# Performance work log

Measured on AMD Instinct MI355X. Metric: run time of the kernel, lower is better.

The kernel has to match this reference:

```python
"""Hybrid parallel-branch decoder trunk: DEPTH layers, each with four gated token-mixing branches and a conv-gated MLP.

Per layer (pre-norm residual):
  h = RMSNorm(x)
  one combined input projection h @ W_in, columns partitioned among:
    A  forgetting attention (FoX): softmax(q.k/sqrt(d) + F_t - F_s), F = cumsum(log sigmoid(forget logits)), QK-norm
    B  Griffin recurrent branch: causal conv(4) -> RG-LRU (associative scan) * gelu(gate branch)
    C  stick-breaking attention: A[t,s] = sigmoid(z_ts) * prod_{s<j<t} (1 - sigmoid(z_tj)), strictly causal
    M  cross-attention into 256 memory tokens (4 heads, QK-norm)
    G  four per-channel merge gates
  each branch -> its own (W_i -> D_MODEL) projection; mixed = sum_i sigmoid(G_i) * branch_i
  x += mixed @ W_out
  x += W_down( silu(causal_conv3(RMSNorm(x) @ W_gate)) * (RMSNorm(x) @ W_val) )

Inputs:  x (BATCH, SEQ, D_MODEL) float32, mem (BATCH, 256, D_MODEL) float32, per-layer parameters stacked on a leading DEPTH axis.
Output:  (BATCH, SEQ, D_MODEL).
"""
import jax, jax.numpy as jnp
from jax import lax

D_MODEL = 1024
BATCH = 2
SEQ = 8192
DEPTH = 4

N_MEM = 256
HEAD_DIM = 64
FOX_HEADS = D_MODEL // HEAD_DIM
FOX_W = FOX_HEADS * HEAD_DIM
SB_HEADS = D_MODEL // HEAD_DIM
SB_W = SB_HEADS * HEAD_DIM
LRU_W = D_MODEL
LRU_BLOCKS = D_MODEL // HEAD_DIM
LRU_BW = LRU_W // LRU_BLOCKS
LRU_CONV = 4
LRU_C = 8.0
MEM_HEADS = 4
MEM_HD = D_MODEL // MEM_HEADS
MEM_W = MEM_HEADS * MEM_HD
N_BRANCH = 4
BRANCH_W = D_MODEL
D_FF = ((8 * D_MODEL // 3 + 255) // 256) * 256
FFN_CONV = 3
Q_BLOCK = 128
EPS = 1e-6
N_IN = 3 * FOX_W + FOX_HEADS + 2 * LRU_W + 3 * SB_W + MEM_W + N_BRANCH * D_MODEL


def _column_slices():
    widths = (("fox_q", FOX_W), ("fox_k", FOX_W), ("fox_v", FOX_W), ("fox_f", FOX_HEADS),
              ("lru_x", LRU_W), ("lru_g", LRU_W),
              ("sb_q", SB_W), ("sb_k", SB_W), ("sb_v", SB_W),
              ("mem_q", MEM_W), ("gates", N_BRANCH * D_MODEL))
    out, start = {}, 0
    for name, w in widths:
        out[name] = (start, start + w)
        start += w
    return out


def _rms(x, g):
    x32 = x.astype(jnp.float32)
    y = x32 * lax.rsqrt(jnp.mean(x32 * x32, axis=-1, keepdims=True) + EPS)
    return (y * g.astype(jnp.float32)).astype(x.dtype)


def _causal_dwconv(x, w, b):
    k, s = w.shape[0], x.shape[1]
    xp = jnp.pad(x, ((0, 0), (k - 1, 0), (0, 0)))
    out = b
    for i in range(k):
        out = out + xp[:, i:i + s] * w[i]
    return out


def _heads(t, n):
    b, s, _ = t.shape
    return t.reshape(b, s, n, -1).transpose(0, 2, 1, 3)


def _merge_heads(t):
    b, h, s, d = t.shape
    return t.transpose(0, 2, 1, 3).reshape(b, s, h * d)


def _fox_attention(q, k, v, log_f):
    b, h, s, d = q.shape
    nb = s // Q_BLOCK
    scale = d ** -0.5
    cum_f = jnp.cumsum(log_f, axis=-1)
    q_blk = q.reshape(b, h, nb, Q_BLOCK, d).transpose(2, 0, 1, 3, 4)
    f_blk = cum_f.reshape(b, h, nb, Q_BLOCK).transpose(2, 0, 1, 3)
    k_pos = jnp.arange(s)

    def block(args):
        qi, fi, bi = args
        q_pos = bi * Q_BLOCK + jnp.arange(Q_BLOCK)
        logits = jnp.einsum('bhqd,bhkd->bhqk', qi, k) * scale + (fi[..., :, None] - cum_f[..., None, :])
        logits = jnp.where(k_pos[None, :] <= q_pos[:, None], logits, -jnp.inf)
        p = jax.nn.softmax(logits, axis=-1)
        return jnp.einsum('bhqk,bhkd->bhqd', p, v)

    out = lax.map(block, (q_blk, f_blk, jnp.arange(nb)))
    return out.transpose(1, 2, 0, 3, 4).reshape(b, h, s, d)


def _stick_breaking_attention(q, k, v):
    b, h, s, d = q.shape
    nb = s // Q_BLOCK
    scale = d ** -0.5
    q_blk = q.reshape(b, h, nb, Q_BLOCK, d).transpose(2, 0, 1, 3, 4)
    k_pos = jnp.arange(s)

    def block(args):
        qi, bi = args
        q_pos = bi * Q_BLOCK + jnp.arange(Q_BLOCK)
        causal = k_pos[None, :] < q_pos[:, None]
        z = jnp.einsum('bhqd,bhkd->bhqk', qi, k) * scale
        log_1m_beta = jnp.where(causal, jax.nn.log_sigmoid(-z), 0.0)
        excl = lax.cumsum(log_1m_beta, axis=3, reverse=True) - log_1m_beta
        weights = jnp.where(causal, jnp.exp(jax.nn.log_sigmoid(z) + excl), 0.0)
        return jnp.einsum('bhqk,bhkd->bhqd', weights, v)

    out = lax.map(block, (q_blk, jnp.arange(nb)))
    return out.transpose(1, 2, 0, 3, 4).reshape(b, h, s, d)


def _mem_attention(q, k, v):
    scale = q.shape[-1] ** -0.5
    p = jax.nn.softmax(jnp.einsum('bhsd,bhmd->bhsm', q, k) * scale, axis=-1)
    return jnp.einsum('bhsm,bhmd->bhsd', p, v)


def _rg_lru_branch(x, gate, conv_w, conv_b, w_a, b_a, w_x, b_x, lam):
    b, s, w = x.shape
    xc = _causal_dwconv(x, conv_w, conv_b).astype(jnp.float32)
    xg = xc.reshape(b, s, LRU_BLOCKS, LRU_BW)
    r = jax.nn.sigmoid(jnp.einsum('bsnd,nde->bsne', xg, w_a).reshape(b, s, w) + b_a)
    i = jax.nn.sigmoid(jnp.einsum('bsnd,nde->bsne', xg, w_x).reshape(b, s, w) + b_x)
    log_a = -LRU_C * r * jax.nn.softplus(-lam)
    a = jnp.exp(log_a)
    u = jnp.sqrt(-jnp.expm1(2.0 * log_a)) * (i * xc)

    def combine(c1, c2):
        a1, h1 = c1
        a2, h2 = c2
        return a1 * a2, a2 * h1 + h2

    _, hs = lax.associative_scan(combine, (a, u), axis=1)
    return hs * jax.nn.gelu(gate.astype(jnp.float32))


def setup_inputs(seed: int = 0) -> dict:
    key = jax.random.key(seed)
    ks = jax.random.split(key, 32)
    f32 = jnp.float32

    def nrm(k, shape, scale):
        return jax.random.normal(k, shape, f32) * scale

    def gain(k, shape):
        return 1.0 + 0.02 * jax.random.normal(k, shape, f32)

    res_scale = (2 * DEPTH) ** -0.5
    u = jax.random.uniform(ks[12], (DEPTH, LRU_W), f32, 0.9, 0.999)
    sig = u ** (1.0 / LRU_C)
    lru_lambda = jnp.log(sig) - jnp.log1p(-sig)
    return {
        "x": nrm(ks[0], (BATCH, SEQ, D_MODEL), 1.0),
        "mem": nrm(ks[1], (BATCH, N_MEM, D_MODEL), 1.0),
        "attn_norm_g": gain(ks[2], (DEPTH, D_MODEL)),
        "mem_norm_g": gain(ks[3], (DEPTH, D_MODEL)),
        "w_in": nrm(ks[4], (DEPTH, D_MODEL, N_IN), D_MODEL ** -0.5),
        "b_forget": jax.random.uniform(ks[5], (DEPTH, FOX_HEADS), f32, 2.0, 6.0),
        "fox_q_norm_g": gain(ks[6], (DEPTH, HEAD_DIM)),
        "fox_k_norm_g": gain(ks[7], (DEPTH, HEAD_DIM)),
        "lru_conv_w": nrm(ks[8], (DEPTH, LRU_CONV, LRU_W), LRU_CONV ** -0.5),
        "lru_conv_b": nrm(ks[9], (DEPTH, LRU_W), 0.01),
        "lru_w_a": nrm(ks[10], (DEPTH, LRU_BLOCKS, LRU_BW, LRU_BW), LRU_BW ** -0.5),
        "lru_b_a": nrm(ks[11], (DEPTH, LRU_W), 0.01),
        "lru_w_x": nrm(ks[13], (DEPTH, LRU_BLOCKS, LRU_BW, LRU_BW), LRU_BW ** -0.5),
        "lru_b_x": nrm(ks[14], (DEPTH, LRU_W), 0.01),
        "lru_lambda": lru_lambda,
        "w_mem_kv": nrm(ks[15], (DEPTH, D_MODEL, 2 * MEM_W), D_MODEL ** -0.5),
        "mem_q_norm_g": gain(ks[16], (DEPTH, MEM_HD)),
        "mem_k_norm_g": gain(ks[17], (DEPTH, MEM_HD)),
        "b_gate": nrm(ks[18], (DEPTH, N_BRANCH, D_MODEL), 0.01),
        "w_branch": nrm(ks[19], (DEPTH, N_BRANCH, BRANCH_W, D_MODEL), BRANCH_W ** -0.5),
        "w_out": nrm(ks[20], (DEPTH, D_MODEL, D_MODEL), D_MODEL ** -0.5 * res_scale),
        "ffn_norm_g": gain(ks[21], (DEPTH, D_MODEL)),
        "w_up": nrm(ks[22], (DEPTH, D_MODEL, 2 * D_FF), D_MODEL ** -0.5),
        "ffn_conv_w": nrm(ks[23], (DEPTH, FFN_CONV, D_FF), FFN_CONV ** -0.5),
        "ffn_conv_b": nrm(ks[24], (DEPTH, D_FF), 0.01),
        "w_down": nrm(ks[25], (DEPTH, D_FF, D_MODEL), D_FF ** -0.5 * res_scale),
    }


def reference(x, mem, attn_norm_g, mem_norm_g, w_in, b_forget, fox_q_norm_g, fox_k_norm_g,
              lru_conv_w, lru_conv_b, lru_w_a, lru_b_a, lru_w_x, lru_b_x, lru_lambda,
              w_mem_kv, mem_q_norm_g, mem_k_norm_g, b_gate, w_branch, w_out,
              ffn_norm_g, w_up, ffn_conv_w, ffn_conv_b, w_down):
    f32 = jnp.float32
    cols = _column_slices()
    b, s, _ = x.shape
    for l in range(DEPTH):
        h = _rms(x, attn_norm_g[l])
        w_l = w_in[l]

        def proj(name):
            lo, hi = cols[name]
            return h @ w_l[:, lo:hi]

        fq = _rms(_heads(proj("fox_q"), FOX_HEADS), fox_q_norm_g[l]).astype(f32)
        fk = _rms(_heads(proj("fox_k"), FOX_HEADS), fox_k_norm_g[l]).astype(f32)
        fv = _heads(proj("fox_v"), FOX_HEADS).astype(f32)
        log_f = jax.nn.log_sigmoid(proj("fox_f").astype(f32) + b_forget[l]).transpose(0, 2, 1)
        y_fox = _merge_heads(_fox_attention(fq, fk, fv, log_f))

        y_lru = _rg_lru_branch(proj("lru_x"), proj("lru_g"), lru_conv_w[l], lru_conv_b[l],
                               lru_w_a[l], lru_b_a[l], lru_w_x[l], lru_b_x[l], lru_lambda[l])

        sq = _heads(proj("sb_q"), SB_HEADS).astype(f32)
        sk = _heads(proj("sb_k"), SB_HEADS).astype(f32)
        sv = _heads(proj("sb_v"), SB_HEADS).astype(f32)
        y_sb = _merge_heads(_stick_breaking_attention(sq, sk, sv))

        mem_n = _rms(mem, mem_norm_g[l])
        w_kv = w_mem_kv[l]
        mk = _rms(_heads(mem_n @ w_kv[:, :MEM_W], MEM_HEADS), mem_k_norm_g[l]).astype(f32)
        mv = _heads(mem_n @ w_kv[:, MEM_W:], MEM_HEADS).astype(f32)
        mq = _rms(_heads(proj("mem_q"), MEM_HEADS), mem_q_norm_g[l]).astype(f32)
        y_mem = _merge_heads(_mem_attention(mq, mk, mv))

        branches = jnp.stack([y_fox, y_lru, y_sb, y_mem], axis=2).astype(x.dtype)
        gates = jax.nn.sigmoid(proj("gates").reshape(b, s, N_BRANCH, D_MODEL) + b_gate[l])
        projected = jnp.einsum('bsnc,ncd->bsnd', branches, w_branch[l])
        mixed = jnp.sum(gates * projected, axis=2)
        x = x + mixed @ w_out[l]

        h2 = _rms(x, ffn_norm_g[l])
        w_u = w_up[l]
        gate_pre = _causal_dwconv(h2 @ w_u[:, :D_FF], ffn_conv_w[l], ffn_conv_b[l])
        val = h2 @ w_u[:, D_FF:]
        x = x + (jax.nn.silu(gate_pre) * val) @ w_down[l]
    return x
```

## Files before the change

kernel.hip:

```cpp
#include <hip/hip_runtime.h>
#include <cstdio>
#include <cstdint>
#include <hip/hip_cooperative_groups.h>

typedef unsigned short bf16_t;
constexpr int BATCH = 2, SEQ = 8192, DM = 1024, DEPTH = 4, T = BATCH * SEQ;
constexpr int NMEM = 256, NIN = 13328, DFF = 2816;
constexpr float EPS = 1e-6f;
constexpr float LOG2E = 1.4426950408889634f;
constexpr float C2 = 0.125f * LOG2E;
constexpr float SB_THR = -104.0f;

__device__ __forceinline__ float bf2f(bf16_t b) { return __uint_as_float(((unsigned)b) << 16); }
__device__ __forceinline__ bf16_t f2bf(float f) { unsigned u = __float_as_uint(f); return (bf16_t)((u + 0x7fffu + ((u >> 16) & 1u)) >> 16); }
__device__ __forceinline__ float bfr(float f) { return bf2f(f2bf(f)); }
__device__ __forceinline__ float wave_sum(float v) {
#pragma unroll
    for (int o = 1; o < 64; o <<= 1) v += __shfl_xor(v, o);
    return v;
}
__device__ __forceinline__ float softplusf(float x) { return fmaxf(x, 0.f) + log1pf(__expf(-fabsf(x))); }
__device__ __forceinline__ float logsigmoidf(float x) { return -softplusf(-x); }
__device__ __forceinline__ float sigmoidf_(float x) { return 1.f / (1.f + __expf(-x)); }
__device__ __forceinline__ float gelu_tanh(float x) { const float u = 0.7978845608028654f * (x + 0.044715f * x * x * x); return 0.5f * x * (1.f + tanhf(u)); }
// ... 835 lines not shown
                    *(u32x4*)(rowp + bj * 128) = w;
                    if (grp == 8) { ss += blo(w.x) * blo(w.x) + bhi(w.x) * bhi(w.x) + blo(w.y) * blo(w.y) + bhi(w.y) * bhi(w.y) + blo(w.z) * blo(w.z) + bhi(w.z) * bhi(w.z) + blo(w.w) * blo(w.w) + bhi(w.w) * bhi(w.w); } }
                if (grp == 8) { ss += __shfl_xor(ss, 16); ss += __shfl_xor(ss, 32); if (fq == 0) mqss[(size_t)row * 16 + (colt >> 8) * 4 + wc] = ss; } }
    } };
struct EpiBf16P { static constexpr bool PERM = true, AFTER_DRAIN = false; bf16_t* O; int ldc; int pad;
    __device__ __forceinline__ void operator()(const AccT& acc, const pg8::Unit& u, int wr, int wc, int fr, int fq) const {
        const int row0 = u.pm * 256 + wr * 64 + fr, col0 = u.pn * 256 + wc * 32 + 8 * fq;
#pragma unroll
        for (int ai = 0; ai < 2; ++ai)
#pragma unroll
            for (int m = 0; m < 4; ++m) { bf16_t* rowp = O + (size_t)(row0 + ai * 128 + m * 16) * ldc + col0;
#pragma unroll
                for (int bj = 0; bj < 2; ++bj) { const f32x4 v0 = acc[ai][bj][m][0], v1 = acc[ai][bj][m][1]; u32x4 w; w.x = pk2(v0[0], v0[1]); w.y = pk2(v0[2], v0[3]); w.z = pk2(v1[0], v1[1]); w.w = pk2(v1[2], v1[3]);
                    *(u32x4*)(rowp + bj * 128) = w; } }
    } };
struct EpiF32 { static constexpr bool PERM = false, AFTER_DRAIN = false; float* O; int ldc; int pad;
    __device__ __forceinline__ void operator()(const AccT& acc, const pg8::Unit& u, int wr, int wc, int fr, int fq) const {
        const int row0 = u.pm * 256 + wr * 64 + fr, col0 = u.pn * 256 + wc * 32 + 4 * fq;
#pragma unroll
        for (int ai = 0; ai < 2; ++ai)
#pragma unroll
            for (int m = 0; m < 4; ++m) { float* rowp = O + (size_t)(row0 + ai * 128 + m * 16) * ldc + col0;
#pragma unroll
                for (int bj = 0; bj < 2; ++bj)
#pragma unroll
                    for (int n = 0; n < 2; ++n) *(f32x4*)(rowp + bj * 128 + n * 16) = acc[ai][bj][m][n]; }
    } };
struct EpiResid { static constexpr bool PERM = false, AFTER_DRAIN = false; const float* base; float* out;
    __device__ __forceinline__ void operator()(const AccT& acc, const pg8::Unit& u, int wr, int wc, int fr, int fq) const {
        const int row0 = u.pm * 256 + wr * 64 + fr, col0 = u.pn * 256 + wc * 32 + 4 * fq;
#pragma unroll
        for (int ai = 0; ai < 2; ++ai)
#pragma unroll
            for (int m = 0; m < 4; ++m) { const size_t off = (size_t)(row0 + ai * 128 + m * 16) * DM + col0;
#pragma unroll
                for (int bj = 0; bj < 2; ++bj)
#pragma unroll
                    for (int n = 0; n < 2; ++n) { const f32x4 b = *(const f32x4*)(base + off + bj * 128 + n * 16); *(f32x4*)(out + off + bj * 128 + n * 16) = b + acc[ai][bj][m][n]; } }
    } };
struct EpiBranch { static constexpr bool PERM = true, AFTER_DRAIN = false; const bf16_t* G; const float* bg; float* MIXF; bf16_t* MIXED;
    __device__ __forceinline__ void operator()(const AccT& acc, const pg8::Unit& u, int wr, int wc, int fr, int fq) const {
        const int i = u.pn >> 2, row0 = u.pm * 256 + wr * 64 + fr, gcol0 = u.pn * 256 + wc * 32 + 8 * fq, mcol0 = (u.pn & 3) * 256 + wc * 32 + 8 * fq;
#pragma unroll
        for (int ai = 0; ai < 2; ++ai)
#pragma unroll
            for (int m = 0; m < 4; ++m) { const int row = row0 + ai * 128 + m * 16; const bf16_t* gp = G + (size_t)row * 4096 + gcol0; const size_t mo = (size_t)row * DM + mcol0;
#pragma unroll
                for (int bj = 0; bj < 2; ++bj) { const u32x4 gw = *(const u32x4*)(gp + bj * 128); const f32x4 b0 = *(const f32x4*)(bg + gcol0 + bj * 128), b1 = *(const f32x4*)(bg + gcol0 + bj * 128 + 4);
                    f32x4 v0 = acc[ai][bj][m][0], v1 = acc[ai][bj][m][1];
                    v0[0] *= fast_sigmoid(blo(gw.x) + b0[0]); v0[1] *= fast_sigmoid(bhi(gw.x) + b0[1]); v0[2] *= fast_sigmoid(blo(gw.y) + b0[2]); v0[3] *= fast_sigmoid(bhi(gw.y) + b0[3]);
                    v1[0] *= fast_sigmoid(blo(gw.z) + b1[0]); v1[1] *= fast_sigmoid(bhi(gw.z) + b1[1]); v1[2] *= fast_sigmoid(blo(gw.w) + b1[2]); v1[3] *= fast_sigmoid(bhi(gw.w) + b1[3]);
                    if (i > 0) { v0 += *(const f32x4*)(MIXF + mo + bj * 128); v1 += *(const f32x4*)(MIXF + mo + bj * 128 + 4); }
                    if (i < 3) { *(f32x4*)(MIXF + mo + bj * 128) = v0; *(f32x4*)(MIXF + mo + bj * 128 + 4) = v1; }
                    else { u32x4 w; w.x = pk2(v0[0], v0[1]); w.y = pk2(v0[2], v0[3]); w.z = pk2(v1[0], v1[1]); w.w = pk2(v1[2], v1[3]); *(u32x4*)(MIXED + mo + bj * 128) = w; } }
                asm volatile("" ::: "memory"); }
    } };
struct EpiSexp { static constexpr bool PERM = true, AFTER_DRAIN = false; bf16_t* E; const float* mqss; float* esum; const float* cb;
    __device__ __forceinline__ void operator()(const AccT& acc, const pg8::Unit& u, int wr, int wc, int fr, int fq) const {
        const int row0 = u.pm * 256 + wr * 64 + fr, col0 = u.pn * 256 + wc * 32 + 8 * fq; const float shift = cb[0];
#pragma unroll
        for (int ai = 0; ai < 2; ++ai)
#pragma unroll
            for (int m = 0; m < 4; ++m) { const int row = row0 + ai * 128 + m * 16; const f32x4 p = *(const f32x4*)(mqss + (size_t)row * 16 + u.pn * 4);
                const float sc = rsqrtf(((p[0] + p[1]) + (p[2] + p[3])) * (1.f / 256.f) + EPS) * (1.f / 16.f); bf16_t* rowp = E + (size_t)row * DM + col0; float sum = 0.f;
#pragma unroll
                for (int bj = 0; bj < 2; ++bj) { const f32x4 v0 = acc[ai][bj][m][0], v1 = acc[ai][bj][m][1]; u32x4 w;
                    w.x = pk2(__expf(v0[0] * sc - shift), __expf(v0[1] * sc - shift)); w.y = pk2(__expf(v0[2] * sc - shift), __expf(v0[3] * sc - shift));
                    w.z = pk2(__expf(v1[0] * sc - shift), __expf(v1[1] * sc - shift)); w.w = pk2(__expf(v1[2] * sc - shift), __expf(v1[3] * sc - shift));
                    *(u32x4*)(rowp + bj * 128) = w;
                    sum += (blo(w.x) + bhi(w.x)) + (blo(w.y) + bhi(w.y)) + (blo(w.z) + bhi(w.z)) + (blo(w.w) + bhi(w.w)); }
                sum += __shfl_xor(sum, 16); sum += __shfl_xor(sum, 32); if (fq == 0) esum[(size_t)row * 16 + u.pn * 4 + wc] = sum;
                asm volatile("" ::: "memory"); }
    } };
struct EpiMemPV { static constexpr bool PERM = true, AFTER_DRAIN = false; bf16_t* Y; const float* esum;
    __device__ __forceinline__ void operator()(const AccT& acc, const pg8::Unit& u, int wr, int wc, int fr, int fq) const {
        const int row0 = u.pm * 256 + wr * 64 + fr, col0 = u.pn * 256 + wc * 32 + 8 * fq;
#pragma unroll
        for (int ai = 0; ai < 2; ++ai)
#pragma unroll
            for (int m = 0; m < 4; ++m) { const int row = row0 + ai * 128 + m * 16; const f32x4 p = *(const f32x4*)(esum + (size_t)row * 16 + u.pn * 4);
                const float il = 1.f / ((p[0] + p[1]) + (p[2] + p[3])); bf16_t* rowp = Y + (size_t)row * DM + col0;
#pragma unroll
                for (int bj = 0; bj < 2; ++bj) { const f32x4 v0 = acc[ai][bj][m][0] * il, v1 = acc[ai][bj][m][1] * il; u32x4 w; w.x = pk2(v0[0], v0[1]); w.y = pk2(v0[2], v0[3]); w.z = pk2(v1[0], v1[1]); w.w = pk2(v1[2], v1[3]);
                    *(u32x4*)(rowp + bj * 128) = w; }
                asm volatile("" ::: "memory"); }
    } };

__device__ __forceinline__ void tr_item(const float* __restrict__ W, int ldw, bf16_t* __restrict__ WT, int ldk, int nblk, LAS float* scr, int item, int lane, int ncopies, int cstride) {
    const int kb = item / nblk, nb = item % nblk, k0 = 64 * kb, n0 = 32 * nb;
#pragma unroll
    for (int i = 0; i < 32; ++i) { const int kk = 2 * i + (lane >> 5); scr[kk * 33 + (lane & 31)] = W[(size_t)(k0 + kk) * ldw + n0 + (lane & 31)]; }
    LDS_WAIT(); asm volatile("" ::: "memory");
    const int c = lane & 7;
#pragma unroll
    for (int j = 0; j < 4; ++j) { const int n = (lane >> 3) + 8 * j; const LAS float* s = scr + (8 * c) * 33 + n;
        u32x4 o; o.x = pk2(s[0 * 33], s[1 * 33]); o.y = pk2(s[2 * 33], s[3 * 33]); o.z = pk2(s[4 * 33], s[5 * 33]); o.w = pk2(s[6 * 33], s[7 * 33]);
        for (int cp = 0; cp < ncopies; ++cp) *(u32x4*)(WT + (size_t)(n0 + n) * ldk + k0 + 8 * c + cp * cstride) = o; }
    LDS_WAIT(); asm volatile("" ::: "memory");
}
__device__ __forceinline__ void norm_row(const float* __restrict__ xrow, const float* __restrict__ g, bf16_t* __restrict__ hrow, const LAS float* WfT, bool do_logf, const float* __restrict__ bfg, float* __restrict__ LOGF, int row, int lane) {
    const f32x4* xr = (const f32x4*)xrow; const f32x4* gr = (const f32x4*)g;
    f32x4 v[4]; float ss = 0.f;
#pragma unroll
    for (int j = 0; j < 4; ++j) { v[j] = xr[lane + 64 * j]; ss += (v[j][0] * v[j][0] + v[j][1] * v[j][1]) + (v[j][2] * v[j][2] + v[j][3] * v[j][3]); }
    ss = wave_sum(ss);
    const float rstd = rsqrtf(ss * (1.f / DM) + EPS);
#pragma unroll
    for (int j = 0; j < 4; ++j) { v[j] = v[j] * rstd * gr[lane + 64 * j];
        uint2 o; o.x = pk2(v[j][0], v[j][1]); o.y = pk2(v[j][2], v[j][3]); ((uint2*)hrow)[lane + 64 * j] = o; }
    if (do_logf) {
        float mine = 0.f;
#pragma unroll 4
        for (int h = 0; h < 16; ++h) { float p = 0.f;
#pragma unroll
            for (int j = 0; j < 4; ++j) { const f32x4 w = *(const LAS f32x4*)(WfT + h * 1024 + (lane + 64 * j) * 4); p += (v[j][0] * w[0] + v[j][1] * w[1]) + (v[j][2] * w[2] + v[j][3] * w[3]); }
            p = wave_sum(p); if (lane == h) mine = p; }
        if (lane < 16) { const int b = row / SEQ, t = row % SEQ; LOGF[((size_t)b * 16 + lane) * SEQ + t] = logsigmoidf(mine + bfg[lane]); }
    }
}
__device__ __forceinline__ void headnorm64_row(bf16_t* row, const float* __restrict__ g, float scale, int lane) {
    u32x4* p = (u32x4*)row + lane * 2; u32x4 a = p[0], b = p[1];
    float v[16] = {blo(a.x), bhi(a.x), blo(a.y), bhi(a.y), blo(a.z), bhi(a.z), blo(a.w), bhi(a.w), blo(b.x), bhi(b.x), blo(b.y), bhi(b.y), blo(b.z), bhi(b.z), blo(b.w), bhi(b.w)};
    float ss = 0.f;
#pragma unroll
    for (int i = 0; i < 16; ++i) ss += v[i] * v[i];
    ss += __shfl_xor(ss, 1); ss += __shfl_xor(ss, 2);
    const float rstd = rsqrtf(ss * (1.f / 64.f) + EPS) * scale; const f32x4* gp = (const f32x4*)(g + (lane & 3) * 16);
#pragma unroll
    for (int i = 0; i < 4; ++i) { const f32x4 gg = gp[i]; v[4 * i] *= rstd * gg[0]; v[4 * i + 1] *= rstd * gg[1]; v[4 * i + 2] *= rstd * gg[2]; v[4 * i + 3] *= rstd * gg[3]; }
    a.x = pk2(v[0], v[1]); a.y = pk2(v[2], v[3]); a.z = pk2(v[4], v[5]); a.w = pk2(v[6], v[7]); b.x = pk2(v[8], v[9]); b.y = pk2(v[10], v[11]); b.z = pk2(v[12], v[13]); b.w = pk2(v[14], v[15]);
    p[0] = a; p[1] = b;
}
__device__ __forceinline__ void cumsum_block(const float* __restrict__ src, float* __restrict__ dst, LAS float* part, int tid) {
    const int lane = tid & 63, wave = tid >> 6; const f32x4* s4 = (const f32x4*)(src + tid * 16); float v[16]; float s = 0.f;
#pragma unroll
    for (int i = 0; i < 4; ++i) { const f32x4 x = s4[i]; s += x[0]; v[4 * i] = s; s += x[1]; v[4 * i + 1] = s; s += x[2]; v[4 * i + 2] = s; s += x[3]; v[4 * i + 3] = s; }
    float incl = s;
#pragma unroll
    for (int o = 1; o < 64; o <<= 1) { const float t_ = __shfl_up(incl, o); if (lane >= o) incl += t_; }
    __syncthreads();
    if (lane == 63) part[wave] = incl;
    __syncthreads();
    float off = incl - s;
    for (int w = 0; w < wave; ++w) off += part[w];
    f32x4* d4 = (f32x4*)(dst + tid * 16);
#pragma unroll
    for (int i = 0; i < 4; ++i) d4[i] = (f32x4){off + v[4 * i], off + v[4 * i + 1], off + v[4 * i + 2], off + v[4 * i + 3]};
}

__device__ __forceinline__ float neg_expm1_small(float x) {
    const float p = -x * (1.f + x * (0.5f + x * (0.16666667f + x * (0.041666668f + x * (0.0083333338f + x * 0.0013888889f)))));
    return x > -0.25f ? p : 1.f - __expf(x);
}
template <bool FINAL> __device__ __forceinline__ void lru_item(int b, int c, int n, const bf16_t* __restrict__ LX, const bf16_t* __restrict__ LG, bf16_t* __restrict__ YL,
        const float* __restrict__ cw, const float* __restrict__ cbias, const float bA, const float bX,
        const float spl, float* APROD, float* HEND, LAS unsigned char* lds, int tid) {
    const int e = tid & 63, tg = tid >> 6, ch = n * 64 + e;
    LAS float* xcT = (LAS float*)lds;
    LAS float* segP = xcT + 64 * 68;
    LAS float* segH = segP + 512, *carP = segH + 512, *carH = carP + 512;
    const LAS float* wAl = (const LAS float*)(lds + 32768);
    const int t0 = c * 64 + tg * 8; const size_t row0 = (size_t)b * SEQ + t0;
    float xw[11];
#pragma unroll
    for (int j = 0; j < 11; ++j) { const int t = t0 + j - 3; xw[j] = t >= 0 ? bf2f(LX[((size_t)b * SEQ + t) * DM + ch]) : 0.f; }
    const float w0 = cw[ch], w1 = cw[DM + ch], w2 = cw[2 * DM + ch], w3 = cw[3 * DM + ch], bc = cbias[ch];
    float xc[8];
#pragma unroll
    for (int j = 0; j < 8; ++j) xc[j] = bc + w3 * xw[j + 3] + w2 * xw[j + 2] + w1 * xw[j + 1] + w0 * xw[j];
    *(LAS f32x4*)(xcT + e * 68 + tg * 8) = (f32x4){xc[0], xc[1], xc[2], xc[3]};
    *(LAS f32x4*)(xcT + e * 68 + tg * 8 + 4) = (f32x4){xc[4], xc[5], xc[6], xc[7]};
    float gl[8];
    if (FINAL) {
#pragma unroll
        for (int j = 0; j < 8; ++j) gl[j] = bf2f(LG[(row0 + j) * DM + ch]);
        float cp = 1.f, chh = 0.f; const int per = (c + 7) >> 3; const int lo = tg * per; int hi = lo + per; if (hi > c) hi = c;
        for (int cc = lo; cc < hi; ++cc) { const size_t si = ((size_t)b * 128 + cc) * DM + ch; const float A = APROD[si], Hc = HEND[si]; chh = A * chh + Hc; cp *= A; }
        carP[tg * 64 + e] = cp; carH[tg * 64 + e] = chh; }
    __syncthreads();
    float ra[8], ri[8];
#pragma unroll
    for (int j = 0; j < 8; ++j) { ra[j] = bA; ri[j] = bX; }
#pragma unroll 8
    for (int d = 0; d < 64; ++d) { const float wad = wAl[d * 64 + e], wxd = wAl[4096 + d * 64 + e];
        const f32x4 x0 = *(const LAS f32x4*)(xcT + d * 68 + tg * 8), x1 = *(const LAS f32x4*)(xcT + d * 68 + tg * 8 + 4);
        ra[0] += x0[0] * wad; ra[1] += x0[1] * wad; ra[2] += x0[2] * wad; ra[3] += x0[3] * wad; ra[4] += x1[0] * wad; ra[5] += x1[1] * wad; ra[6] += x1[2] * wad; ra[7] += x1[3] * wad;
        ri[0] += x0[0] * wxd; ri[1] += x0[1] * wxd; ri[2] += x0[2] * wxd; ri[3] += x0[3] * wxd; ri[4] += x1[0] * wxd; ri[5] += x1[1] * wxd; ri[6] += x1[2] * wxd; ri[7] += x1[3] * wxd; }
    float av[8], uv[8]; float P = 1.f, Hh = 0.f;
#pragma unroll
    for (int j = 0; j < 8; ++j) { const float rr = fast_sigmoid(ra[j]), ii = fast_sigmoid(ri[j]); const float la = -8.f * rr * spl; av[j] = __expf(la); uv[j] = __builtin_amdgcn_sqrtf(neg_expm1_small(2.f * la)) * (ii * xc[j]);
        Hh = av[j] * Hh + uv[j]; P *= av[j]; }
    segP[tg * 64 + e] = P; segH[tg * 64 + e] = Hh;
    __syncthreads();
    if (FINAL) {
        float h = 0.f;
#pragma unroll
        for (int s = 0; s < 8; ++s) h = carP[s * 64 + e] * h + carH[s * 64 + e];
        for (int t2 = 0; t2 < tg; ++t2) h = segP[t2 * 64 + e] * h + segH[t2 * 64 + e];
#pragma unroll
        for (int j = 0; j < 8; ++j) { h = av[j] * h + uv[j]; YL[(row0 + j) * DM + ch] = f2bf(h * fast_gelu(gl[j])); }
    } else if (tg == 7) {
        float h = 0.f, p = 1.f;
#pragma unroll
        for (int s = 0; s < 8; ++s) { h = segP[s * 64 + e] * h + segH[s * 64 + e]; p *= segP[s * 64 + e]; }
        const size_t si = ((size_t)b * 128 + c) * DM + ch; APROD[si] = p; HEND[si] = h;
    }
    __syncthreads();
}
template <bool FINAL> __device__ __forceinline__ void lru_pass(int l, int bx, int G, const float* const* in, const bf16_t* LX, const bf16_t* LG, bf16_t* YL, float* APROD, float* HEND, LAS unsigned char* lds, int tid) {
    const int n = bx & 15, e = tid & 63, ch = n * 64 + e;
    { const float* wa = in[10] + (size_t)l * 65536 + (size_t)n * 4096; const float* wx = in[12] + (size_t)l * 65536 + (size_t)n * 4096; LAS float* wl = (LAS float*)(lds + 32768);
        for (int i = tid; i < 4096; i += MEGA_THREADS) { wl[i] = wa[i]; wl[4096 + i] = wx[i]; } }
    __syncthreads();
    const float bA = in[11][l * DM + ch], bX = in[13][l * DM + ch], spl = softplusf(-in[14][l * DM + ch]);
    for (int it = bx; it < 4096; it += G) lru_item<FINAL>(it >> 11, (it >> 4) & 127, n, LX, LG, YL, in[8] + (size_t)l * 4 * DM, in[9] + l * DM, bA, bX, spl, APROD, HEND, lds, tid);
}

__device__ __forceinline__ void sb_wave(int b, int h, int qw0, const bf16_t* Q, const bf16_t* __restrict__ K, const bf16_t* __restrict__ V, bf16_t* O, LAS unsigned char* vl, int lane) {
    const int r32 = lane & 31, hi = lane >> 5; const size_t rowbase = (size_t)b * SEQ;
    const bf16_t* Qw = Q + (rowbase + qw0) * DM + h * 64;
    bf16x8_t qr[4];
#pragma unroll
    for (int d0 = 0; d0 < 4; ++d0) qr[d0] = *(const bf16x8_t*)(Qw + (size_t)r32 * DM + d0 * 16 + hi * 8);
    const bf16_t* Kh = K + rowbase * DM + h * 64; const bf16_t* Vh = V + rowbase * DM + h * 64;
    f32x16_t o0 = {}, o1 = {}; float R = 0.f; const int qabs = qw0 + r32;
    int kt = qw0 >> 5;
    bf16x8_t kf[4]; u32x4 vr[4];
#define SB_LOAD(KF, VR, kt_) do { _Pragma("unroll") for (int d0 = 0; d0 < 4; ++d0) KF[d0] = *(const bf16x8_t*)(Kh + (size_t)((kt_) * 32 + r32) * DM + d0 * 16 + hi * 8); \
        _Pragma("unroll") for (int it = 0; it < 4; ++it) { const int chunk = lane + 64 * it; VR[it] = *(const u32x4*)(Vh + (size_t)((kt_) * 32 + (chunk >> 3)) * DM + (chunk & 7) * 8); } } while (0)
    SB_LOAD(kf, vr, kt);
    const unsigned vbase = (unsigned)(size_t)vl;
    for (;;) {
        bf16x8_t kn[4]; u32x4 vn[4]; const bool more = kt > 0;
        if (more) SB_LOAD(kn, vn, kt - 1); else {
#pragma unroll
            for (int i = 0; i < 4; ++i) { kn[i] = kf[i]; vn[i] = vr[i]; } }
        f32x16_t st = {};
#pragma unroll
        for (int d0 = 0; d0 < 4; ++d0) st = __builtin_amdgcn_mfma_f32_32x32x16_bf16(kf[d0], qr[d0], st, 0, 0, 0);
#pragma unroll
        for (int it = 0; it < 4; ++it) { const int chunk = lane + 64 * it, row = chunk >> 3, c16 = chunk & 7; *(LAS u32x4*)(vl + (c16 >> 2) * 2048 + row * 64 + (c16 & 3) * 16) = vr[it]; }
        float l1[16], lb[16]; bool val[16];
#pragma unroll
        for (int r = 0; r < 16; ++r) { const int kv = kt * 32 + (r & 3) + 8 * (r >> 2) + 4 * hi; val[r] = kv < qabs; const float z = st[r] * 0.125f; const float sp = fast_softplus(z); l1[r] = val[r] ? -sp : 0.f; lb[r] = z - sp; }
        float w[16]; float tail = 0.f;
#pragma unroll
        for (int g = 3; g >= 0; --g) { const float qs = (l1[4 * g] + l1[4 * g + 1]) + (l1[4 * g + 2] + l1[4 * g + 3]); const float pq = __shfl_xor(qs, 32);
            const float after = tail + (hi == 0 ? pq : 0.f) + R; tail += qs + pq;
            const float e2 = l1[4 * g + 3], e1 = e2 + l1[4 * g + 2], e0 = e1 + l1[4 * g + 1];
            w[4 * g + 3] = val[4 * g + 3] ? __expf(lb[4 * g + 3] + after) : 0.f; w[4 * g + 2] = val[4 * g + 2] ? __expf(lb[4 * g + 2] + after + e2) : 0.f;
            w[4 * g + 1] = val[4 * g + 1] ? __expf(lb[4 * g + 1] + after + e1) : 0.f; w[4 * g] = val[4 * g] ? __expf(lb[4 * g] + after + e0) : 0.f; }
        R += tail;
        u32x4 p0, p1; p0.x = attn_body::cvtpk_s(w[0], w[1]); p0.y = attn_body::cvtpk_s(w[2], w[3]); p0.z = attn_body::cvtpk_s(w[4], w[5]); p0.w = attn_body::cvtpk_s(w[6], w[7]);
        p1.x = attn_body::cvtpk_s(w[8], w[9]); p1.y = attn_body::cvtpk_s(w[10], w[11]); p1.z = attn_body::cvtpk_s(w[12], w[13]); p1.w = attn_body::cvtpk_s(w[14], w[15]);
        const bf16x8_t pa0 = __builtin_bit_cast(bf16x8_t, p0), pa1 = __builtin_bit_cast(bf16x8_t, p1);
        const attn_body::lds_cptr vp = (attn_body::lds_cptr)vl + (4 * hi + ((lane & 15) >> 2)) * 64 + ((lane >> 4) & 1) * 32 + (lane & 3) * 8;
#define SB_VF(d0, s) ({ const attn_body::s16x4 lo_ = attn_body::vtr(vp + (d0) * 2048 + (s) * 1024), hi_ = attn_body::vtr(vp + (d0) * 2048 + (s) * 1024 + 512); \
            (bf16x8_t){lo_[0], lo_[1], lo_[2], lo_[3], hi_[0], hi_[1], hi_[2], hi_[3]}; })
        o0 = __builtin_amdgcn_mfma_f32_32x32x16_bf16(pa0, SB_VF(0, 0), o0, 0, 0, 0);
        o1 = __builtin_amdgcn_mfma_f32_32x32x16_bf16(pa0, SB_VF(1, 0), o1, 0, 0, 0);
        o0 = __builtin_amdgcn_mfma_f32_32x32x16_bf16(pa1, SB_VF(0, 1), o0, 0, 0, 0);
        o1 = __builtin_amdgcn_mfma_f32_32x32x16_bf16(pa1, SB_VF(1, 1), o1, 0, 0, 0);
        if (!more) break;
        if (__all(R < SB_THR)) break;
#pragma unroll
        for (int i = 0; i < 4; ++i) { kf[i] = kn[i]; vr[i] = vn[i]; }
        --kt;
    }
#undef SB_LOAD
#undef SB_VF
    (void)vbase;
    bf16_t* Ow = O + (rowbase + qw0) * DM + h * 64;
#pragma unroll
    for (int r = 0; r < 16; ++r) { const int q = (r & 3) + 8 * (r >> 2) + 4 * hi; Ow[(size_t)q * DM + r32] = f2bf(o0[r]); Ow[(size_t)q * DM + 32 + r32] = f2bf(o1[r]); }
}

#ifndef DBG_NOLOGF
#define DBG_NOLOGF 0
#endif
#ifndef EN_FOX
#define EN_FOX 1
#endif
#ifndef EN_SB
#define EN_SB 1
#endif
#ifndef EN_LRU
#define EN_LRU 1
#endif
#ifndef EN_GEMM
#define EN_GEMM 1
#endif
#ifndef EN_THIN
#define EN_THIN 1
#endif
enum { SUB_CONV = 1, SUB_NORM = 2, SUB_HEADNORM = 4, SUB_CUMSUM = 8, SUB_LRU = 16, SUB_SB = 32, SUB_MEM = 64, SUB_FOX = 128, SUB_ALL = 255 };
constexpr int N_PRO = 3, N_PER_LAYER = 10, N_PHASES = N_PRO + DEPTH * N_PER_LAYER;
struct MArgs { Ptrs P; int ph_lo, ph_hi, sub, pad; };

__global__ void __launch_bounds__(MEGA_THREADS, 2) mega(MArgs a) {
    extern __shared__ __attribute__((aligned(16))) unsigned char lds_raw[];
    LAS unsigned char* lds = (LAS unsigned char*)lds_raw;
    cg::grid_group grid = cg::this_grid();
    { volatile LAS unsigned* st0 = (volatile LAS unsigned*)(lds + XB_LDS_OFF); if (threadIdx.x == 0) { st0[0] = 0u; st0[1] = 0u; } __syncthreads();
      if (a.ph_hi - a.ph_lo > 2) (void)xcd_barrier_post((unsigned*)(a.P.ws + WS_BAR), st0); }
    for (int ph = a.ph_lo; ph < a.ph_hi; ++ph) {
    int tid = threadIdx.x; asm volatile("" : "+v"(tid));
    const int lane = tid & 63, wave = __builtin_amdgcn_readfirstlane(tid >> 6);
    int zs = 0; asm volatile("" : "+s"(zs));
    const int G = gridDim.x + zs, bx = blockIdx.x + zs, sub = a.sub + zs, vcu = (G % 8 == 0) ? (bx % 8) * (G / 8) + bx / 8 : bx;
    const int gw = vcu * NWV + wave, NGW = G * NWV;
    unsigned char* ws = a.P.ws + zs; const float* const* in = a.P.in + zs; float* out = a.P.out + zs;
    bf16_t* H = (bf16_t*)(ws + WS_H); bf16_t* PROJ = (bf16_t*)(ws + WS_PROJ); bf16_t* GATES = (bf16_t*)(ws + WS_GATES); bf16_t* Eb = (bf16_t*)(ws + WS_E);
    bf16_t *FQ = PROJ, *FK = PROJ + (size_t)T * DM, *FV = PROJ + 2 * (size_t)T * DM, *LX = PROJ + 3 * (size_t)T * DM, *LG = PROJ + 4 * (size_t)T * DM, *SQ = PROJ + 5 * (size_t)T * DM,
           *SK = PROJ + 6 * (size_t)T * DM, *SV = PROJ + 7 * (size_t)T * DM, *MQ = PROJ + 8 * (size_t)T * DM;
    bf16_t* YL = (bf16_t*)(ws + WS_YL);
    float *LOGF = (float*)(ws + WS_LOGF), *FB = (float*)(ws + WS_FB), *MQSS = (float*)(ws + WS_MQSS), *ESUM = (float*)(ws + WS_ESUM), *CB = (float*)(ws + WS_CB);
    bf16_t* MEMN = (bf16_t*)(ws + WS_MEMN); float* MEMRAW = (float*)(ws + WS_MEMRAW); bf16_t *MK = (bf16_t*)(ws + WS_MK), *MVT = (bf16_t*)(ws + WS_MVT);
    float *APROD = (float*)(ws + WS_LRU), *HEND = APROD + (size_t)BATCH * 128 * DM;
    bf16_t* WKVT = (bf16_t*)(ws + WS_WKVT);
    bf16_t *WIN_T = (bf16_t*)(ws + WS_WT + WT_IN), *WBR_T = (bf16_t*)(ws + WS_WT + WT_BR), *WOUT_T = (bf16_t*)(ws + WS_WT + WT_OUT), *WUP_T = (bf16_t*)(ws + WS_WT + WT_UP), *WDN_T = (bf16_t*)(ws + WS_WT + WT_DN);
    bf16_t *GV = (bf16_t*)(ws + WS_GV), *ACT = (bf16_t*)(ws + WS_ACT);

        if (ph < N_PRO) {
            if (ph == 0) {
                LAS float* scr = (LAS float*)(lds + wave * 8448);
                for (int it = gw; it < 4 * 1024; it += NGW) { const int l = it >> 10; tr_item(in[15] + (size_t)l * DM * 2048, 2048, WKVT + (size_t)l * 2048 * DM, DM, 64, scr, it & 1023, lane, 1, 0); }
                for (int m = gw; m < 4 * 512; m += NGW) { const int l = m >> 9, r = m & 511; norm_row(in[1] + (size_t)r * DM, in[3] + l * DM, MEMN + (size_t)m * DM, (const LAS float*)lds, false, nullptr, nullptr, 0, lane); }
            } else if (ph == 1) {
                LocOrder<LocMemKV> S; S.so.init(4 * 512, 2048, G, bx); S.loc = LocMemKV{(const char*)MEMN, (const char*)WKVT};
                if (EN_GEMM) pg8::gemm_phase<EpiF32, LocOrder<LocMemKV>, true, true>(lds, pg8::Gemm{DM, DM, DM}, S, EpiF32{MEMRAW, 2048, 0});
            } else {
                for (int m = gw; m < 4 * 512; m += NGW) { const int l = m >> 9, r = m & 511, b = r >> 8, mi = r & 255; const float* raw = MEMRAW + (size_t)m * 2048;
                    const f32x4 gk = *(const f32x4*)(in[17] + l * 256 + lane * 4), gq = *(const f32x4*)(in[16] + l * 256 + lane * 4); const f32x4 gg = gk * gq;
#pragma unroll
                    for (int h = 0; h < 4; ++h) { const f32x4 k = *(const f32x4*)(raw + h * 256 + lane * 4); const float ss = wave_sum((k[0] * k[0] + k[1] * k[1]) + (k[2] * k[2] + k[3] * k[3]));
                        const float rstd = rsqrtf(ss * (1.f / 256.f) + EPS); uint2 o; o.x = pk2(k[0] * rstd * gg[0], k[1] * rstd * gg[1]); o.y = pk2(k[2] * rstd * gg[2], k[3] * rstd * gg[3]);
                        *(uint2*)(MK + ((size_t)l * 512 + (size_t)b * 256 + mi) * DM + h * 256 + lane * 4) = o;
                        const f32x4 v = *(const f32x4*)(raw + 1024 + h * 256 + lane * 4); bf16_t* vt = MVT + (size_t)l * 512 * DM + (((size_t)b * 4 + h) * 256 + lane * 4) * 256 + mi;
                        vt[0] = f2bf(v[0]); vt[256] = f2bf(v[1]); vt[512] = f2bf(v[2]); vt[768] = f2bf(v[3]); }
                    if (r == 0) { float mx = fmaxf(fmaxf(fabsf(gg[0]), fabsf(gg[1])), fmaxf(fabsf(gg[2]), fabsf(gg[3])));
#pragma unroll
                        for (int o = 1; o < 64; o <<= 1) mx = fmaxf(mx, __shfl_xor(mx, o));
                        if (lane == 0) CB[l] = 16.f * mx; } }
            }
        } else {
            const int l = (ph - N_PRO) / N_PER_LAYER, sp = (ph - N_PRO) % N_PER_LAYER;
            const float* xcur = l == 0 ? in[0] : out;
            if (sp == 0) {
                if (sub & SUB_NORM) { LAS float* WfT = (LAS float*)lds; const float* wf = in[4] + (size_t)l * DM * NIN + 3072;
                    for (int i = tid; i < 16 * 1024; i += MEGA_THREADS) { const int k = i >> 4, h = i & 15; WfT[h * 1024 + k] = wf[(size_t)k * NIN + h]; } }
                __syncthreads();
                if (sub & SUB_CONV) { LAS float* scr = (LAS float*)(lds + 65536 + wave * 8448);
                    const float* win = in[4] + (size_t)l * DM * NIN;
                    for (int it = gw; it < 13440; it += NGW) { int r = it;
                        if (r < 1536) { tr_item(win, NIN, WIN_T, DM, 96, scr, r, lane, 1, 0); continue; } r -= 1536;
                        if (r < 5120) { tr_item(win + 3088, NIN, WIN_T + (size_t)3072 * DM, DM, 320, scr, r, lane, 1, 0); continue; } r -= 5120;
                        if (r < 2048) { const int i = r >> 9; tr_item(in[19] + ((size_t)l * 4 + i) * DM * DM, DM, WBR_T + (size_t)i * DM * DM, DM, 32, scr, r & 511, lane, 1, 0); continue; } r -= 2048;
                        if (r < 512) { tr_item(in[20] + (size_t)l * DM * DM, DM, WOUT_T, DM, 32, scr, r, lane, 1, 0); continue; } r -= 512;
                        if (r < 2816) { tr_item(in[22] + (size_t)l * DM * 2 * DFF, 2 * DFF, WUP_T, DM, 176, scr, r, lane, 1, 0); continue; } r -= 2816;
                        tr_item(in[25] + (size_t)l * DFF * DM, DM, WDN_T, DFF, 32, scr, r, lane, 1, 0); } }
                if (sub & SUB_NORM) for (int m = gw; m < T; m += NGW) norm_row(xcur + (size_t)m * DM, in[2] + l * DM, H + (size_t)m * DM, (const LAS float*)lds, !DBG_NOLOGF, in[5] + l * 16, LOGF, m, lane);
            } else if (sp == 1) {
                LocOrder<LocStd> S; S.so.init(T, 13312, G, bx); S.loc = LocStd{(const char*)H, (const char*)WIN_T, 256 * 1024 * 2, 256 * 1024 * 2};
                if (EN_GEMM) pg8::gemm_phase<EpiProj, LocOrder<LocStd>, true, true>(lds, pg8::Gemm{DM, DM, DM}, S, EpiProj{PROJ, GATES, MQSS});
            } else if (sp == 2) {
                if (sub & SUB_HEADNORM) { for (int m = gw; m < 2 * T; m += NGW) { if (m < T) headnorm64_row(FQ + (size_t)m * DM, in[6] + l * 64, C2, lane); else headnorm64_row(FK + (size_t)(m - T) * DM, in[7] + l * 64, 1.f, lane); } }
                if ((sub & SUB_CUMSUM) && bx < 32) cumsum_block(LOGF + (size_t)bx * SEQ, FB + (size_t)bx * SEQ, (LAS float*)lds, tid);
                __syncthreads();
// ... 146 lines not shown
```

Before: 8.263 ms.

## Use bf16 MFMA for RG-LRU gate matmuls and prefetch next LRU tile

The RG-LRU per-block gate projections (two 64x64 matrices per channel block) now run through 32x32x16 bf16 MFMA instead of scalar FP32 FMAs out of LDS. Weights are transposed and stored as bf16 in LDS, and the convolved input is stored as bf16. The next item's input loads are software-prefetched into registers, and the carry buffers are double-buffered by parity so the trailing barrier can be dropped. The bf16 rounding of the gate inputs and weights changes numerics slightly, and the extra registers may lower occupancy.

```diff
diff --git a/kernel.hip b/kernel.hip
--- a/kernel.hip
+++ b/kernel.hip
@@ -1011,43 +1011,42 @@
     const float p = -x * (1.f + x * (0.5f + x * (0.16666667f + x * (0.041666668f + x * (0.0083333338f + x * 0.0013888889f)))));
     return x > -0.25f ? p : 1.f - __expf(x);
 }
-template <bool FINAL> __device__ __forceinline__ void lru_item(int b, int c, int n, const bf16_t* __restrict__ LX, const bf16_t* __restrict__ LG, bf16_t* __restrict__ YL,
-        const float* __restrict__ cw, const float* __restrict__ cbias, const float bA, const float bX,
-        const float spl, float* APROD, float* HEND, LAS unsigned char* lds, int tid) {
-    const int e = tid & 63, tg = tid >> 6, ch = n * 64 + e;
-    LAS float* xcT = (LAS float*)lds;
-    LAS float* segP = xcT + 64 * 68;
-    LAS float* segH = segP + 512, *carP = segH + 512, *carH = carP + 512;
-    const LAS float* wAl = (const LAS float*)(lds + 32768);
+constexpr int LRU_XCB = 0, LRU_WT = 9216, LRU_R = LRU_WT + 18432, LRU_SEG = LRU_R + 33792;
+template <bool FINAL> __device__ __forceinline__ void lru_load(int it, int n, const bf16_t* __restrict__ LX, const bf16_t* __restrict__ LG, float (&xw)[11], float (&gl)[8], int tid) {
+    const int b = it >> 11, c = (it >> 4) & 127, e = tid & 63, tg = tid >> 6, ch = n * 64 + e, t0 = c * 64 + tg * 8;
+#pragma unroll
+    for (int j = 0; j < 11; ++j) { const int t = t0 + j - 3; xw[j] = t >= 0 ? bf2f(LX[((size_t)b * SEQ + t) * DM + ch]) : 0.f; }
+    if (FINAL) {
+#pragma unroll
+        for (int j = 0; j < 8; ++j) gl[j] = bf2f(LG[((size_t)b * SEQ + t0 + j) * DM + ch]); }
+}
+template <bool FINAL> __device__ __forceinline__ void lru_item(int b, int c, int n, const float (&xw)[11], const float (&gl)[8], bf16_t* __restrict__ YL,
+        const float w0, const float w1, const float w2, const float w3, const float bc, const float bA, const float bX,
+        const float spl, float* APROD, float* HEND, LAS unsigned char* lds, int tid, int par) {
+    const int e = tid & 63, tg = tid >> 6, ch = n * 64 + e, lane = e, wv = tg;
+    LAS float* R = (LAS float*)(lds + LRU_R);
+    LAS float* segP = (LAS float*)(lds + LRU_SEG);
+    LAS float* segH = segP + 512, *carP = segH + 512 + par * 1024, *carH = carP + 512;
     const int t0 = c * 64 + tg * 8; const size_t row0 = (size_t)b * SEQ + t0;
-    float xw[11];
-#pragma unroll
-    for (int j = 0; j < 11; ++j) { const int t = t0 + j - 3; xw[j] = t >= 0 ? bf2f(LX[((size_t)b * SEQ + t) * DM + ch]) : 0.f; }
-    const float w0 = cw[ch], w1 = cw[DM + ch], w2 = cw[2 * DM + ch], w3 = cw[3 * DM + ch], bc = cbias[ch];
     float xc[8];
 #pragma unroll
-    for (int j = 0; j < 8; ++j) xc[j] = bc + w3 * xw[j + 3] + w2 * xw[j + 2] + w1 * xw[j + 1] + w0 * xw[j];
-    *(LAS f32x4*)(xcT + e * 68 + tg * 8) = (f32x4){xc[0], xc[1], xc[2], xc[3]};
-    *(LAS f32x4*)(xcT + e * 68 + tg * 8 + 4) = (f32x4){xc[4], xc[5], xc[6], xc[7]};
-    float gl[8];
+    for (int j = 0; j < 8; ++j) { xc[j] = bc + w3 * xw[j + 3] + w2 * xw[j + 2] + w1 * xw[j + 1] + w0 * xw[j]; *(LAS bf16_t*)(lds + LRU_XCB + (tg * 8 + j) * 144 + e * 2) = f2bf(xc[j]); }
     if (FINAL) {
-#pragma unroll
-        for (int j = 0; j < 8; ++j) gl[j] = bf2f(LG[(row0 + j) * DM + ch]);
         float cp = 1.f, chh = 0.f; const int per = (c + 7) >> 3; const int lo = tg * per; int hi = lo + per; if (hi > c) hi = c;
         for (int cc = lo; cc < hi; ++cc) { const size_t si = ((size_t)b * 128 + cc) * DM + ch; const float A = APROD[si], Hc = HEND[si]; chh = A * chh + Hc; cp *= A; }
         carP[tg * 64 + e] = cp; carH[tg * 64 + e] = chh; }
     __syncthreads();
-    float ra[8], ri[8];
-#pragma unroll
-    for (int j = 0; j < 8; ++j) { ra[j] = bA; ri[j] = bX; }
-#pragma unroll 8
-    for (int d = 0; d < 64; ++d) { const float wad = wAl[d * 64 + e], wxd = wAl[4096 + d * 64 + e];
-        const f32x4 x0 = *(const LAS f32x4*)(xcT + d * 68 + tg * 8), x1 = *(const LAS f32x4*)(xcT + d * 68 + tg * 8 + 4);
-        ra[0] += x0[0] * wad; ra[1] += x0[1] * wad; ra[2] += x0[2] * wad; ra[3] += x0[3] * wad; ra[4] += x1[0] * wad; ra[5] += x1[1] * wad; ra[6] += x1[2] * wad; ra[7] += x1[3] * wad;
-        ri[0] += x0[0] * wxd; ri[1] += x0[1] * wxd; ri[2] += x0[2] * wxd; ri[3] += x0[3] * wxd; ri[4] += x1[0] * wxd; ri[5] += x1[1] * wxd; ri[6] += x1[2] * wxd; ri[7] += x1[3] * wxd; }
+    { const int th = wv & 1, cb = wv >> 1, r32 = lane & 31, hi = lane >> 5; f32x16_t acc = {};
+#pragma unroll
+        for (int ks = 0; ks < 4; ++ks) { const bf16x8_t af = *(const LAS bf16x8_t*)(lds + LRU_XCB + (32 * th + r32) * 144 + (16 * ks + 8 * hi) * 2), bfr = *(const LAS bf16x8_t*)(lds + LRU_WT + (32 * cb + r32) * 144 + (16 * ks + 8 * hi) * 2);
+            acc = __builtin_amdgcn_mfma_f32_32x32x16_bf16(af, bfr, acc, 0, 0, 0); }
+#pragma unroll
+        for (int r = 0; r < 16; ++r) R[(32 * th + (r & 3) + 8 * (r >> 2) + 4 * hi) * 132 + 32 * cb + r32] = acc[r]; }
+    __syncthreads();
     float av[8], uv[8]; float P = 1.f, Hh = 0.f;
 #pragma unroll
-    for (int j = 0; j < 8; ++j) { const float rr = fast_sigmoid(ra[j]), ii = fast_sigmoid(ri[j]); const float la = -8.f * rr * spl; av[j] = __expf(la); uv[j] = __builtin_amdgcn_sqrtf(neg_expm1_small(2.f * la)) * (ii * xc[j]);
+    for (int j = 0; j < 8; ++j) { const float ra = bA + R[(tg * 8 + j) * 132 + e], ri = bX + R[(tg * 8 + j) * 132 + 64 + e];
+        const float rr = fast_sigmoid(ra), ii = fast_sigmoid(ri); const float la = -8.f * rr * spl; av[j] = __expf(la); uv[j] = __builtin_amdgcn_sqrtf(neg_expm1_small(2.f * la)) * (ii * xc[j]);
         Hh = av[j] * Hh + uv[j]; P *= av[j]; }
     segP[tg * 64 + e] = P; segH[tg * 64 + e] = Hh;
     __syncthreads();
@@ -1064,15 +1063,28 @@
         for (int s = 0; s < 8; ++s) { h = segP[s * 64 + e] * h + segH[s * 64 + e]; p *= segP[s * 64 + e]; }
         const size_t si = ((size_t)b * 128 + c) * DM + ch; APROD[si] = p; HEND[si] = h;
     }
-    __syncthreads();
 }
 template <bool FINAL> __device__ __forceinline__ void lru_pass(int l, int bx, int G, const float* const* in, const bf16_t* LX, const bf16_t* LG, bf16_t* YL, float* APROD, float* HEND, LAS unsigned char* lds, int tid) {
     const int n = bx & 15, e = tid & 63, ch = n * 64 + e;
-    { const float* wa = in[10] + (size_t)l * 65536 + (size_t)n * 4096; const float* wx = in[12] + (size_t)l * 65536 + (size_t)n * 4096; LAS float* wl = (LAS float*)(lds + 32768);
-        for (int i = tid; i < 4096; i += MEGA_THREADS) { wl[i] = wa[i]; wl[4096 + i] = wx[i]; } }
+    { const float* wa = in[10] + (size_t)l * 65536 + (size_t)n * 4096; const float* wx = in[12] + (size_t)l * 65536 + (size_t)n * 4096;
+        for (int i = tid; i < 8192; i += MEGA_THREADS) { const int mat = i >> 12, d = (i >> 6) & 63, ee = i & 63; *(LAS bf16_t*)(lds + LRU_WT + (mat * 64 + ee) * 144 + d * 2) = f2bf(mat ? wx[i & 4095] : wa[i & 4095]); } }
+    const float* cw = in[8] + (size_t)l * 4 * DM; const float w0 = cw[ch], w1 = cw[DM + ch], w2 = cw[2 * DM + ch], w3 = cw[3 * DM + ch], bc = in[9][l * DM + ch];
+    const float bA = in[11][l * DM + ch], bX = in[13][l * DM + ch], spl = softplusf(-in[14][l * DM + ch]);
+    float xwn[11], gln[8];
+#pragma unroll
+    for (int j = 0; j < 8; ++j) gln[j] = 0.f;
+    lru_load<FINAL>(bx, n, LX, LG, xwn, gln, tid);
+    int par = 0;
+    for (int it = bx; it < 4096; it += G) {
+        float xw[11], gl[8];
+#pragma unroll
+        for (int j = 0; j < 11; ++j) xw[j] = xwn[j];
+#pragma unroll
+        for (int j = 0; j < 8; ++j) gl[j] = gln[j];
+        if (it + G < 4096) lru_load<FINAL>(it + G, n, LX, LG, xwn, gln, tid);
+        lru_item<FINAL>(it >> 11, (it >> 4) & 127, n, xw, gl, YL, w0, w1, w2, w3, bc, bA, bX, spl, APROD, HEND, lds, tid, par); par ^= 1;
+    }
     __syncthreads();
-    const float bA = in[11][l * DM + ch], bX = in[13][l * DM + ch], spl = softplusf(-in[14][l * DM + ch]);
-    for (int it = bx; it < 4096; it += G) lru_item<FINAL>(it >> 11, (it >> 4) & 127, n, LX, LG, YL, in[8] + (size_t)l * 4 * DM, in[9] + l * DM, bA, bX, spl, APROD, HEND, lds, tid);
 }
 
 __device__ __forceinline__ void sb_wave(int b, int h, int qw0, const bf16_t* Q, const bf16_t* __restrict__ K, const bf16_t* __restrict__ V, bf16_t* O, LAS unsigned char* vl, int lane) {
```

After: 7.807 ms. -5.5%, faster.
